# Performance work log

Measured on AMD Instinct MI355X. Metric: run time of the kernel, lower is better.

The kernel has to match this reference:

```python
"""Hybrid bidirectional encoder trunk (Hymba-style parallel head groups, Conformer macaron FFNs).

Each of DEPTH layers computes:
  x = x + 0.5 * SwiGLU_1(RMSNorm(x))
  h = RMSNorm(x); z = h @ W_in  -> [q | k | v | u | g] column partition
  a = windowed GQA over q,k,v (|t-s| <= 128, ALiBi bias, learned per-head sink logit)
  c = chunked spatial gating: gelu(u) * (W_s RMSNorm(gelu(g)) + b), W_s mixes 128 positions per chunk per head
  x = x + concat(a, c) @ W_out
  x = x + 0.5 * SwiGLU_2(RMSNorm(x))
then a final RMSNorm. The same parameters process two request groups:
  x_prompt (BATCH, SEQ, D_MODEL) -> y_prompt (BATCH, SEQ, D_MODEL)
  x_sample (DEC_BATCH, DEC_SEQ, D_MODEL) -> y_sample (DEC_BATCH, DEC_SEQ, D_MODEL)
"""
import jax, jax.numpy as jnp
from jax import lax

D_MODEL = 1024
BATCH = 2
SEQ = 8192
DEPTH = 2
DEC_BATCH = 8
DEC_SEQ = 2048

HEAD_DIM = 64
N_ATTN_HEADS = 8
N_KV_HEADS = 2
ATTN_WIDTH = N_ATTN_HEADS * HEAD_DIM
KV_WIDTH = N_KV_HEADS * HEAD_DIM
N_GMLP_HEADS = 8
GMLP_WIDTH = N_GMLP_HEADS * HEAD_DIM
MIX_WIDTH = ATTN_WIDTH + GMLP_WIDTH
IN_PROJ_WIDTH = ATTN_WIDTH + 2 * KV_WIDTH + 2 * GMLP_WIDTH
WINDOW = 128
BLOCK = 128
CHUNK = 128
D_FF = 2816
EPS = 1e-6


def rms_norm(x, gain):
    x32 = x.astype(jnp.float32)
    y = x32 * lax.rsqrt(jnp.mean(x32 * x32, axis=-1, keepdims=True) + EPS)
    return (y * gain.astype(jnp.float32)).astype(x.dtype)


def swiglu(x, w_gate, w_up, w_down):
    return (jax.nn.silu(x @ w_gate) * (x @ w_up)) @ w_down


def windowed_gqa(q, k, v, sink, slopes):
    b, s = q.shape[0], q.shape[1]
    nb = s // BLOCK
    g = N_ATTN_HEADS // N_KV_HEADS
    qb = q.reshape(b, nb, BLOCK, N_KV_HEADS, g, HEAD_DIM)

    def band(t):
        tp = jnp.pad(t, ((0, 0), (BLOCK, BLOCK), (0, 0), (0, 0)))
        tp = tp.reshape(b, nb + 2, BLOCK, N_KV_HEADS, HEAD_DIM)
        return jnp.concatenate([tp[:, :-2], tp[:, 1:-1], tp[:, 2:]], axis=2)

    kb, vb = band(k), band(v)
    scores = jnp.einsum('bnqkgd,bnskd->bnkgqs', qb, kb).astype(jnp.float32) * (HEAD_DIM ** -0.5)
    qi = jnp.arange(BLOCK)[:, None]
    kj = jnp.arange(3 * BLOCK)[None, :]
    rel = kj - BLOCK - qi
    kpos = (jnp.arange(nb) * BLOCK)[:, None, None] - BLOCK + kj[None]
    valid = (jnp.abs(rel) <= WINDOW)[None] & (kpos >= 0) & (kpos < s)
    dist = jnp.abs(rel).astype(jnp.float32)
    alibi = -slopes.astype(jnp.float32).reshape(N_KV_HEADS, g)[:, :, None, None] * dist
    scores = jnp.where(valid[None, :, None, None], scores + alibi[None, None], -jnp.inf)
    sink_l = sink.astype(jnp.float32).reshape(N_KV_HEADS, g)[None, None, :, :, None, None]
    m = jnp.maximum(jnp.max(scores, axis=-1, keepdims=True), sink_l)
    p = jnp.exp(scores - m)
    denom = jnp.sum(p, axis=-1, keepdims=True) + jnp.exp(sink_l - m)
    probs = (p / denom).astype(v.dtype)
    out = jnp.einsum('bnkgqs,bnskd->bnqkgd', probs, vb)
    return out.reshape(b, s, ATTN_WIDTH)


def chunked_spatial_gating(u, gv, v_gain, w_s, b_s):
    b, s = u.shape[0], u.shape[1]
    nc = s // CHUNK
    u = jax.nn.gelu(u)
    gv = jax.nn.gelu(gv)
    gh = gv.reshape(b, s, N_GMLP_HEADS, HEAD_DIM)
    gh = rms_norm(gh, v_gain.reshape(N_GMLP_HEADS, HEAD_DIM))
    gh = gh.reshape(b, nc, CHUNK, N_GMLP_HEADS, HEAD_DIM)
    mixed = jnp.einsum('hts,bnshd->bnthd', w_s.astype(gh.dtype), gh)
    mixed = mixed + b_s.T.astype(gh.dtype)[None, None, :, :, None]
    out = u.reshape(b, nc, CHUNK, N_GMLP_HEADS, HEAD_DIM) * mixed
    return out.reshape(b, s, GMLP_WIDTH)


def trunk(x, norm_ffn1, w1_gate, w1_up, w1_down, norm_mix, w_in, sink, gmlp_v_gain,
          w_spatial, b_spatial, w_out, norm_ffn2, w2_gate, w2_up, w2_down, norm_final):
    b, s, _ = x.shape
    slopes = 2.0 ** (-8.0 * jnp.arange(1, N_ATTN_HEADS + 1, dtype=jnp.float32) / N_ATTN_HEADS)
    o1 = ATTN_WIDTH
    o2 = o1 + KV_WIDTH
    o3 = o2 + KV_WIDTH
    o4 = o3 + GMLP_WIDTH
    for l in range(DEPTH):
        h = rms_norm(x, norm_ffn1[l])
        x = x + 0.5 * swiglu(h, w1_gate[l], w1_up[l], w1_down[l])
        h = rms_norm(x, norm_mix[l])
        z = h @ w_in[l]
        q = z[..., :o1].reshape(b, s, N_ATTN_HEADS, HEAD_DIM)
        k = z[..., o1:o2].reshape(b, s, N_KV_HEADS, HEAD_DIM)
        v = z[..., o2:o3].reshape(b, s, N_KV_HEADS, HEAD_DIM)
        u = z[..., o3:o4]
        gv = z[..., o4:]
        a = windowed_gqa(q, k, v, sink[l], slopes)
        c = chunked_spatial_gating(u, gv, gmlp_v_gain[l], w_spatial[l], b_spatial[l])
        x = x + jnp.concatenate([a, c], axis=-1) @ w_out[l]
        h = rms_norm(x, norm_ffn2[l])
        x = x + 0.5 * swiglu(h, w2_gate[l], w2_up[l], w2_down[l])
    return rms_norm(x, norm_final)


def setup_inputs(seed: int = 0) -> dict:
    key = jax.random.key(seed)
    ks = jax.random.split(key, 20)
    f32 = jnp.float32

    def nrm(k, shape, scale):
        return jax.random.normal(k, shape, f32) * scale

    def gain(k, shape):
        return jnp.ones(shape, f32) + 0.02 * jax.random.normal(k, shape, f32)

    return {
        "x_prompt": jax.random.normal(ks[0], (BATCH, SEQ, D_MODEL), f32),
        "x_sample": jax.random.normal(ks[1], (DEC_BATCH, DEC_SEQ, D_MODEL), f32),
        "norm_ffn1": gain(ks[2], (DEPTH, D_MODEL)),
        "w1_gate": nrm(ks[3], (DEPTH, D_MODEL, D_FF), D_MODEL ** -0.5),
        "w1_up": nrm(ks[4], (DEPTH, D_MODEL, D_FF), D_MODEL ** -0.5),
        "w1_down": nrm(ks[5], (DEPTH, D_FF, D_MODEL), D_FF ** -0.5),
        "norm_mix": gain(ks[6], (DEPTH, D_MODEL)),
        "w_in": nrm(ks[7], (DEPTH, D_MODEL, IN_PROJ_WIDTH), D_MODEL ** -0.5),
        "sink": nrm(ks[8], (DEPTH, N_ATTN_HEADS), 0.5),
        "gmlp_v_gain": gain(ks[9], (DEPTH, GMLP_WIDTH)),
        "w_spatial": nrm(ks[10], (DEPTH, N_GMLP_HEADS, CHUNK, CHUNK), CHUNK ** -0.5),
        "b_spatial": gain(ks[11], (DEPTH, N_GMLP_HEADS, CHUNK)),
        "w_out": nrm(ks[12], (DEPTH, MIX_WIDTH, D_MODEL), MIX_WIDTH ** -0.5),
        "norm_ffn2": gain(ks[13], (DEPTH, D_MODEL)),
        "w2_gate": nrm(ks[14], (DEPTH, D_MODEL, D_FF), D_MODEL ** -0.5),
        "w2_up": nrm(ks[15], (DEPTH, D_MODEL, D_FF), D_MODEL ** -0.5),
        "w2_down": nrm(ks[16], (DEPTH, D_FF, D_MODEL), D_FF ** -0.5),
        "norm_final": gain(ks[17], (D_MODEL,)),
    }


def reference(x_prompt, x_sample, norm_ffn1, w1_gate, w1_up, w1_down, norm_mix, w_in, sink,
              gmlp_v_gain, w_spatial, b_spatial, w_out, norm_ffn2, w2_gate, w2_up, w2_down,
              norm_final):
    y_prompt = trunk(x_prompt, norm_ffn1, w1_gate, w1_up, w1_down, norm_mix, w_in, sink,
                     gmlp_v_gain, w_spatial, b_spatial, w_out, norm_ffn2, w2_gate, w2_up,
                     w2_down, norm_final)
    y_sample = trunk(x_sample, norm_ffn1, w1_gate, w1_up, w1_down, norm_mix, w_in, sink,
                     gmlp_v_gain, w_spatial, b_spatial, w_out, norm_ffn2, w2_gate, w2_up,
                     w2_down, norm_final)
    return (y_prompt, y_sample)
```

## Files before the change

### kernel.hip

```cpp
#define WT_LAST_ONLY 1
#include <hip/hip_runtime.h>
#include <hip/hip_cooperative_groups.h>
#include <cstdio>
#include <cstdint>
#include <cmath>
namespace cg = cooperative_groups;
namespace pg8 {
#define PG8_LAS __attribute__((address_space(3)))
typedef unsigned short bf16_t;
typedef short bf16x8 __attribute__((ext_vector_type(8)));
typedef float f32x4 __attribute__((ext_vector_type(4)));
typedef unsigned u32x4 __attribute__((ext_vector_type(4)));
constexpr int BM = 256, BK = 64, HALF = 128, HTB = HALF * BK * 2  , STAGE_BYTES = 8 * HTB, NXCD = 8, WGM = 8;

__host__ __device__ __forceinline__ int lds_byte(int r, int c) { const int st = (r >> 4) * 2 + (c >> 5), rr = r & 15, cc = c & 31, ob = rr * 64 + cc * 2; return st * 1024 + (ob ^ (((ob >> 9) & 1) << 5)); }
__host__ __device__ __forceinline__ void stage_rc(int b, int& R, int& C) { const int st = b / 1024, sb = b % 1024, swz = sb ^ (((sb >> 9) & 1) << 5); R = (st >> 1) * 16 + swz / 64; C = (st & 1) * 32 + (swz % 64) / 2; }
__host__ __device__ __forceinline__ int perm32(int rho) { const int n = rho >> 4, i = rho & 15; return 8 * (i >> 2) + 4 * n + (i & 3); }

struct Unit { int pm, pn; };
struct Gemm { const bf16_t* A; const bf16_t* Bt; int M, N, K; };

struct StaticOrder {
    int nM, nN, nwg, G, c;
    __host__ __device__ void init(int M, int N, int G_, int c_) { nM = M / BM; nN = N / BM; nwg = nM * nN; G = G_; c = c_; }
    __host__ __device__ bool next(int i, Unit& u) const {
        const long L = (long)i * G + c; if (L >= nwg) return false;
        int wgid = (int)L; { const int q = nwg / NXCD, r = nwg % NXCD, xcd = wgid % NXCD, off = wgid / NXCD; wgid = (xcd < r ? xcd * (q + 1) : r * (q + 1) + (xcd - r) * q) + off; }
        const int nig = WGM * nN, gid = wgid / nig, fm = gid * WGM, gsz = (nM - fm) < WGM ? (nM - fm) : WGM;
        u.pm = fm + ((wgid % nig) % gsz); u.pn = (wgid % nig) / gsz; return true;
    }
    __device__ __forceinline__ void a_ready(const Unit&) const {}
    __device__ __forceinline__ void done(const Unit&) const {}
};

__device__ __forceinline__ unsigned cvt_pk_bf16(float lo, float hi) { unsigned r; asm volatile("v_cvt_pk_bf16_f32 %0, %1, %2" : "=v"(r) : "v"(lo), "v"(hi)); return r; }
typedef float f32x2 __attribute__((ext_vector_type(2)));
constexpr float RMS_EPS = 1e-6f;
__device__ __forceinline__ int opaque_v(int v) { asm volatile("" : "+v"(v)); return v; }
constexpr float K_LOG2E = 1.4426950408889634f;
__device__ __forceinline__ float fast_exp2(float x) { return __builtin_amdgcn_exp2f(x); }
__device__ __forceinline__ float fast_rcp(float x) { return __builtin_amdgcn_rcpf(x); }
__device__ __forceinline__ float silu_f(float g) { return g * fast_rcp(1.0f + fast_exp2(-K_LOG2E * g)); }
__device__ __forceinline__ float gelu_tanh_f(float v) { const float t = v * (1.0f + 0.044715f * v * v); return v * fast_rcp(1.0f + fast_exp2(-2.3022081978f * t)); }
typedef unsigned long long ss_t;
constexpr float SS_SCALE = 1048576.0f;
__device__ __forceinline__ ss_t ss_fix(float s) { return (ss_t)(s * SS_SCALE + 0.5f); }
__device__ __forceinline__ float rs_of(ss_t v) { return __builtin_amdgcn_rsqf((float)v * (1.0f / (1024.0f * SS_SCALE)) + RMS_EPS); }
__device__ __forceinline__ float row_rs(const ss_t* ss, int row) { return __builtin_amdgcn_rsqf((float)ss[row] * (1.0f / (1024.0f * SS_SCALE)) + RMS_EPS); }

#ifndef EPI_WT
#define EPI_WT 1
#endif
#ifndef WT_LAST_ONLY
#define WT_LAST_ONLY 0
#endif
#define WT_SEL(last) (WT_LAST_ONLY ? (last) : true)
__device__ __forceinline__ void store16_out(bf16_t* base, size_t nbytes, size_t elem_off, u32x4 w, bool wt) {
    if (EPI_WT && wt) { const __amdgpu_buffer_rsrc_t rs = __builtin_amdgcn_make_buffer_rsrc((void*)base, (short)0, (int)nbytes, 0x00020000);
        __builtin_amdgcn_raw_buffer_store_b128(w, rs, (unsigned)(elem_off * 2), 0,   16); }
    else *(u32x4*)(base + elem_off) = w;
}
__device__ __forceinline__ f32x2 swiglu_pk(f32x2 ag, f32x2 au, float rsn, float rs2) {
    const f32x2 t = ag * rsn; f32x2 e; e.x = fast_exp2(t.x); e.y = fast_exp2(t.y);
    const f32x2 den = e + 1.0f; f32x2 r; r.x = fast_rcp(den.x); r.y = fast_rcp(den.y);
    return ((ag * au) * rs2) * r;
}
struct EpiSwiglu {
    static constexpr bool PERM = true, AFTER_DRAIN = false;
    bf16_t* H; int ldh; const ss_t* ss;
    __device__ __forceinline__ void operator()(const f32x4 (&acc)[2][2][4][2], const Unit& u, int wr, int wc, int fr, int fq, bool last) const {
        const int row0 = u.pm * BM + wr * 64 + fr, col0 = u.pn * HALF + wc * 32 + 8 * fq;
        ss_t sv[2][4];
#pragma unroll
        for (int ai = 0; ai < 2; ++ai)
#pragma unroll
            for (int m = 0; m < 4; ++m) sv[ai][m] = ss[row0 + ai * HALF + m * 16];
#pragma unroll
        for (int ai = 0; ai < 2; ++ai)
#pragma unroll
            for (int m = 0; m < 4; ++m) {
                const int row = row0 + ai * HALF + m * 16; const float rs = rs_of(sv[ai][m]), rsn = -K_LOG2E * rs, rs2 = rs * rs;
                const f32x4 ag0 = acc[ai][0][m][0], ag1 = acc[ai][0][m][1], au0 = acc[ai][1][m][0], au1 = acc[ai][1][m][1];
                const f32x2 h0 = swiglu_pk((f32x2){ag0[0], ag0[1]}, (f32x2){au0[0], au0[1]}, rsn, rs2), h1 = swiglu_pk((f32x2){ag0[2], ag0[3]}, (f32x2){au0[2], au0[3]}, rsn, rs2);
                const f32x2 h2 = swiglu_pk((f32x2){ag1[0], ag1[1]}, (f32x2){au1[0], au1[1]}, rsn, rs2), h3 = swiglu_pk((f32x2){ag1[2], ag1[3]}, (f32x2){au1[2], au1[3]}, rsn, rs2);
                u32x4 w; w.x = cvt_pk_bf16(h0.x, h0.y); w.y = cvt_pk_bf16(h1.x, h1.y); w.z = cvt_pk_bf16(h2.x, h2.y); w.w = cvt_pk_bf16(h3.x, h3.y);
                store16_out(H, (size_t)32768 * 2816 * 2, (size_t)row * ldh + col0, w, WT_SEL(last));
                asm volatile("" ::: "memory");
            }
    }
};
__device__ __forceinline__ float bfl(unsigned w) { return __builtin_bit_cast(float, w << 16); }
__device__ __forceinline__ float bfh(unsigned w) { return __builtin_bit_cast(float, w & 0xffff0000u); }
struct EpiResid {
    static constexpr bool PERM = true, AFTER_DRAIN = false;
    bf16_t* XB; ss_t* ssn; float scale;
    __device__ __forceinline__ void operator()(const f32x4 (&acc)[2][2][4][2], const Unit& u, int wr, int wc, int fr, int fq, bool last) const {
        const int row0 = u.pm * BM + wr * 64 + fr, col0 = u.pn * BM + wc * 32 + 8 * fq;
#pragma unroll
        for (int ai = 0; ai < 2; ++ai) {
            u32x4 xw[4][2];
#pragma unroll
            for (int m = 0; m < 4; ++m)
#pragma unroll
                for (int bj = 0; bj < 2; ++bj) xw[m][bj] = *(const u32x4*)(XB + (size_t)(row0 + ai * HALF + m * 16) * 1024 + col0 + bj * HALF);
#pragma unroll
            for (int m = 0; m < 4; ++m) {
                const int row = row0 + ai * HALF + m * 16; float s = 0.f;
#pragma unroll
                for (int bj = 0; bj < 2; ++bj) {
                    bf16_t* xp = XB + (size_t)row * 1024 + col0 + bj * HALF;
                    const u32x4 w0 = xw[m][bj];
                    f32x4 x0 = (f32x4){bfl(w0.x), bfh(w0.x), bfl(w0.y), bfh(w0.y)}, x1 = (f32x4){bfl(w0.z), bfh(w0.z), bfl(w0.w), bfh(w0.w)};
                    x0 = x0 + acc[ai][bj][m][0] * scale; x1 = x1 + acc[ai][bj][m][1] * scale;
                    s += (x0[0] * x0[0] + x0[1] * x0[1]) + (x0[2] * x0[2] + x0[3] * x0[3]) + (x1[0] * x1[0] + x1[1] * x1[1]) + (x1[2] * x1[2] + x1[3] * x1[3]);
                    u32x4 w; w.x = cvt_pk_bf16(x0[0], x0[1]); w.y = cvt_pk_bf16(x0[2], x0[3]); w.z = cvt_pk_bf16(x1[0], x1[1]); w.w = cvt_pk_bf16(x1[2], x1[3]);
                    store16_out(XB, (size_t)32768 * 1024 * 2, (size_t)row * 1024 + col0 + bj * HALF, w, WT_SEL(last));
                }
                s += __shfl_xor(s, 16); s += __shfl_xor(s, 32);
                if (fq == 0 && ssn) atomicAdd(ssn + row, ss_fix(s));
            }
            asm volatile("" ::: "memory");
        }
    }
};
struct EpiInProj {
    static constexpr bool PERM = true, AFTER_DRAIN = false;
    bf16_t* Z; const ss_t* ss; const float* vgain;
    __device__ __forceinline__ void operator()(const f32x4 (&acc)[2][2][4][2], const Unit& u, int wr, int wc, int fr, int fq, bool last) const {
        const int row0 = u.pm * BM + wr * 64 + fr, pn = u.pn;
        const int mode = pn < 2 ? 0 : (pn == 2 ? 1 : (pn < 5 ? 2 : 3));
        int colb[2]; f32x4 gv[2][2];
#pragma unroll
        for (int bj = 0; bj < 2; ++bj) {
            colb[bj] = mode == 3 ? 1280 + 64 * (4 * (pn - 5) + wc) + 32 * bj + 8 * fq : 256 * pn + 128 * bj + 32 * wc + 8 * fq;
#pragma unroll
            for (int n = 0; n < 2; ++n) gv[bj][n] = mode == 3 ? *(const f32x4*)(vgain + (colb[bj] - 1280) + 4 * n) : (f32x4){1.f, 1.f, 1.f, 1.f};
        }
        ss_t sv[2][4];
#pragma unroll
        for (int ai = 0; ai < 2; ++ai)
#pragma unroll
            for (int m = 0; m < 4; ++m) sv[ai][m] = ss[row0 + ai * HALF + m * 16];
#pragma unroll
        for (int ai = 0; ai < 2; ++ai)
#pragma unroll
            for (int m = 0; m < 4; ++m) {
                const int row = row0 + ai * HALF + m * 16; const float rs = rs_of(sv[ai][m]);
                f32x4 v[2][2];
#pragma unroll
                for (int bj = 0; bj < 2; ++bj)
#pragma unroll
                    for (int n = 0; n < 2; ++n) v[bj][n] = acc[ai][bj][m][n] * rs;
                if (mode == 0) {
#pragma unroll
                    for (int bj = 0; bj < 2; ++bj)
#pragma unroll
                        for (int n = 0; n < 2; ++n) v[bj][n] = v[bj][n] * (0.125f * K_LOG2E);
                } else if (mode >= 2) {
#pragma unroll
                    for (int bj = 0; bj < 2; ++bj)
#pragma unroll
                        for (int n = 0; n < 2; ++n)
#pragma unroll
                            for (int e = 0; e < 4; ++e) v[bj][n][e] = gelu_tanh_f(v[bj][n][e]);
                    if (mode == 3) {
                        float q = 0.f;
#pragma unroll
                        for (int bj = 0; bj < 2; ++bj)
#pragma unroll
                            for (int n = 0; n < 2; ++n) q += (v[bj][n][0] * v[bj][n][0] + v[bj][n][1] * v[bj][n][1]) + (v[bj][n][2] * v[bj][n][2] + v[bj][n][3] * v[bj][n][3]);
                        q += __shfl_xor(q, 16); q += __shfl_xor(q, 32);
                        const float r2 = __builtin_amdgcn_rsqf(q * (1.0f / 64.0f) + RMS_EPS);
#pragma unroll
                        for (int bj = 0; bj < 2; ++bj)
#pragma unroll
                            for (int n = 0; n < 2; ++n) v[bj][n] = v[bj][n] * r2 * gv[bj][n];
                    }
                }
#pragma unroll
                for (int bj = 0; bj < 2; ++bj) {
                    u32x4 w; w.x = cvt_pk_bf16(v[bj][0][0], v[bj][0][1]); w.y = cvt_pk_bf16(v[bj][0][2], v[bj][0][3]); w.z = cvt_pk_bf16(v[bj][1][0], v[bj][1][1]); w.w = cvt_pk_bf16(v[bj][1][2], v[bj][1][3]);
                    store16_out(Z, (size_t)32768 * 1792 * 2, (size_t)row * 1792 + colb[bj], w, WT_SEL(last));
                }
                asm volatile("" ::: "memory");
            }
    }
};

template <class Epi, class Sched, bool ALIGN_EPI = false, bool SP2 = false>
__device__ __forceinline__ void gemm_phase(PG8_LAS unsigned char* lds, const Gemm g, const Sched& S, const Epi& E) {
    const int tid = opaque_v((int)threadIdx.x), wid = __builtin_amdgcn_readfirstlane(tid >> 6), lane = tid & 63, wr = wid >> 2, wc = wid & 3, fr = lane & 15, fq = lane >> 4;
    const int K = g.K, nt = K / BK;
    unsigned voffA[2], voffB[2];
#pragma unroll
    for (int i = 0; i < 2; ++i) { int R, C; stage_rc(tid * 16 + i * 8192, R, C); const int Rb = Epi::PERM ? ((R & ~31) + perm32(R & 31)) : R;
        voffA[i] = (unsigned)(R * K + C) * 2u; voffB[i] = (unsigned)(Rb * K + C) * 2u; }
    const size_t kstep = (size_t)(BK * 2);
    const size_t hstep = (size_t)HALF * K * 2;
    const size_t tstep = 2 * hstep;
    const unsigned ldsw = (unsigned)wid * 1024u;
    const int aoff = lds_byte(wr * 64 + fr, fq * 8), boff = lds_byte(wc * 32 + fr, fq * 8);
#define PG8_SA(b, h) (((b) * 2 + (h)) * HTB)
#define PG8_SB(b, h) ((4 + (b) * 2 + (h)) * HTB)
#define PG8_STAGE(bufoff, gbase, voff) do { _Pragma("unroll") for (int _i = 0; _i < 2; ++_i) \
        __builtin_amdgcn_global_load_lds((const unsigned*)((const char*)(gbase) + (voff)[_i]), (PG8_LAS unsigned*)(lds + (bufoff) + ldsw + _i * 8192), 16, 0, 0); } while (0)
#define PG8_LDA(dst, b, h) do { _Pragma("unroll") for (int m = 0; m < 4; ++m) _Pragma("unroll") for (int k = 0; k < 2; ++k) dst[m][k] = *(const PG8_LAS bf16x8*)(lds + PG8_SA(b, h) + aoff + m * 2048 + k * 1024); } while (0)
#define PG8_LDB(dst, b, h) do { _Pragma("unroll") for (int n = 0; n < 2; ++n) _Pragma("unroll") for (int k = 0; k < 2; ++k) dst[n][k] = *(const PG8_LAS bf16x8*)(lds + PG8_SB(b, h) + boff + n * 2048 + k * 1024); } while (0)
#define PG8_MMA(ai, bj, At, Bt) do { __builtin_amdgcn_s_setprio(1); _Pragma("unroll") for (int m = 0; m < 4; ++m) _Pragma("unroll") for (int n = 0; n < 2; ++n) _Pragma("unroll") for (int k = 0; k < 2; ++k) \
        acc[ai][bj][m][n] = __builtin_amdgcn_mfma_f32_16x16x32_bf16(Bt[n][k], At[m][k], acc[ai][bj][m][n], 0, 0, 0); __builtin_amdgcn_s_setprio(0); } while (0)
#define PG8_WAIT_V(n) asm volatile("s_waitcnt vmcnt(" #n ")" ::: "memory")
#define PG8_WAIT_L(n) asm volatile("s_waitcnt lgkmcnt(" #n ")" ::: "memory")
#define PG8_BAR __builtin_amdgcn_s_barrier()
#define PG8_SCHED __builtin_amdgcn_sched_barrier(0)
    Unit cur, nxt; int ui = 0;
    if (!S.next(0, cur)) return;
    f32x4 acc[2][2][4][2];
#pragma unroll
    for (int a = 0; a < 2; ++a)
#pragma unroll
        for (int b = 0; b < 2; ++b)
#pragma unroll
            for (int m = 0; m < 4; ++m)
#pragma unroll
                for (int n = 0; n < 2; ++n) acc[a][b][m][n] = (f32x4){0.f, 0.f, 0.f, 0.f};
    bf16x8 At[4][2], B0[2][2], B1[2][2];
    const char* cA = (const char*)g.A + (size_t)cur.pm * tstep; const char* cB = (const char*)g.Bt + (size_t)cur.pn * tstep;
    S.a_ready(cur);
    if constexpr (SP2) {
        PG8_STAGE(PG8_SB(0, 0), cB, voffB); PG8_STAGE(PG8_SB(0, 1), cB + hstep, voffB); PG8_STAGE(PG8_SA(0, 0), cA, voffA); PG8_STAGE(PG8_SA(0, 1), cA + hstep, voffA);
        if (wr == 1) PG8_BAR;
        PG8_WAIT_V(2); PG8_BAR;
        PG8_STAGE(PG8_SB(1, 0), cB + kstep, voffB); PG8_STAGE(PG8_SA(1, 0), cA + kstep, voffA); PG8_STAGE(PG8_SB(1, 1), cB + hstep + kstep, voffB);
        PG8_WAIT_V(6); PG8_BAR;
    } else {
        PG8_STAGE(PG8_SB(0, 0), cB, voffB); PG8_STAGE(PG8_SA(0, 0), cA, voffA); PG8_STAGE(PG8_SB(0, 1), cB + hstep, voffB); PG8_STAGE(PG8_SA(0, 1), cA + hstep, voffA);
        if (wr == 1) PG8_BAR;
        PG8_WAIT_V(4); PG8_BAR;
        PG8_STAGE(PG8_SB(1, 0), cB + kstep, voffB); PG8_STAGE(PG8_SA(1, 0), cA + kstep, voffA); PG8_STAGE(PG8_SB(1, 1), cB + hstep + kstep, voffB);
        PG8_WAIT_V(6); PG8_BAR;
    }
    for (;;) {
        const bool has_next = S.next(ui + 1, nxt);
        const char* nA = has_next ? (const char*)g.A + (size_t)nxt.pm * tstep : cA; const char* nB = has_next ? (const char*)g.Bt + (size_t)nxt.pn * tstep : cB;
        for (int t = 0; t < nt; t += 2) {
            const bool last = (t == nt - 2);
            const char* a1 = cA + (size_t)(t + 1) * kstep;
            const char* a2 = last ? nA : cA + (size_t)(t + 2) * kstep; const char* b2 = last ? nB : cB + (size_t)(t + 2) * kstep;
            const char* a3 = a2 + kstep; const char* b3 = b2 + kstep;
            if (last && has_next) S.a_ready(nxt);
            if constexpr (SP2) {
            PG8_LDB(B0, 0, 0); PG8_LDB(B1, 0, 1); PG8_SCHED; PG8_LDA(At, 0, 0); PG8_STAGE(PG8_SA(1, 1), a1 + hstep, voffA);
            PG8_WAIT_V(8); PG8_WAIT_L(0); PG8_BAR; PG8_MMA(0, 0, At, B0); PG8_MMA(0, 1, At, B1); PG8_BAR; PG8_SCHED;
            PG8_LDA(At, 0, 1); PG8_STAGE(PG8_SB(0, 0), b2, voffB); PG8_STAGE(PG8_SB(0, 1), b2 + hstep, voffB); PG8_STAGE(PG8_SA(0, 0), a2, voffA);
            PG8_WAIT_V(8); PG8_WAIT_L(0); PG8_BAR; PG8_MMA(1, 0, At, B0); PG8_MMA(1, 1, At, B1); PG8_BAR; PG8_SCHED;
            PG8_LDB(B0, 1, 0); PG8_LDB(B1, 1, 1); PG8_SCHED; PG8_LDA(At, 1, 0); PG8_STAGE(PG8_SA(0, 1), a2 + hstep, voffA);
            PG8_WAIT_V(8); PG8_WAIT_L(0); PG8_BAR; PG8_MMA(0, 0, At, B0); PG8_MMA(0, 1, At, B1); PG8_BAR; PG8_SCHED;
            PG8_LDA(At, 1, 1); PG8_STAGE(PG8_SB(1, 0), b3, voffB); PG8_STAGE(PG8_SB(1, 1), b3 + hstep, voffB); PG8_STAGE(PG8_SA(1, 0), a3, voffA);
            PG8_WAIT_V(8); PG8_WAIT_L(0); PG8_BAR; PG8_MMA(1, 0, At, B0); PG8_MMA(1, 1, At, B1); PG8_BAR; PG8_SCHED;
            } else {
            PG8_LDB(B0, 0, 0); PG8_SCHED; PG8_LDA(At, 0, 0); PG8_STAGE(PG8_SA(1, 1), a1 + hstep, voffA);
            PG8_WAIT_L(8); PG8_BAR; PG8_WAIT_L(0); PG8_MMA(0, 0, At, B0); PG8_BAR; PG8_SCHED;
            PG8_LDB(B1, 0, 1); PG8_STAGE(PG8_SB(0, 0), b2, voffB);
            PG8_BAR; PG8_WAIT_L(0); PG8_MMA(0, 1, At, B1); PG8_BAR;
            PG8_LDA(At, 0, 1); PG8_STAGE(PG8_SA(0, 0), a2, voffA);
            PG8_BAR; PG8_WAIT_L(0); PG8_MMA(1, 0, At, B0); PG8_BAR; PG8_SCHED;
            PG8_STAGE(PG8_SB(0, 1), b2 + hstep, voffB);
            PG8_WAIT_V(6); PG8_BAR; PG8_MMA(1, 1, At, B1); PG8_BAR;
            PG8_LDB(B0, 1, 0); PG8_SCHED; PG8_LDA(At, 1, 0); PG8_STAGE(PG8_SA(0, 1), a2 + hstep, voffA);
            PG8_WAIT_L(8); PG8_BAR; PG8_WAIT_L(0); PG8_MMA(0, 0, At, B0); PG8_BAR; PG8_SCHED;
            PG8_LDB(B1, 1, 1); PG8_STAGE(PG8_SB(1, 0), b3, voffB);
            PG8_BAR; PG8_WAIT_L(0); PG8_MMA(0, 1, At, B1); PG8_BAR;
            PG8_LDA(At, 1, 1); PG8_STAGE(PG8_SA(1, 0), a3, voffA);
            PG8_BAR; PG8_WAIT_L(0); PG8_MMA(1, 0, At, B0); PG8_BAR; PG8_SCHED;
            PG8_STAGE(PG8_SB(1, 1), b3 + hstep, voffB);
            PG8_WAIT_V(6); PG8_BAR; PG8_MMA(1, 1, At, B1); PG8_BAR;
            }
        }
        if constexpr (ALIGN_EPI) { if (wr == 0) PG8_BAR; }
        if constexpr (!Epi::AFTER_DRAIN) { E(acc, cur, wr, wc, fr, fq, !has_next); S.done(cur); }
        if (!has_next) break;
#pragma unroll
        for (int a = 0; a < 2; ++a)
#pragma unroll
            for (int b = 0; b < 2; ++b)
#pragma unroll
                for (int m = 0; m < 4; ++m)
#pragma unroll
                    for (int n = 0; n < 2; ++n) acc[a][b][m][n] = (f32x4){0.f, 0.f, 0.f, 0.f};
        cur = nxt; cA = nA; cB = nB; ++ui;
        if constexpr (ALIGN_EPI) { if (wr == 1) PG8_BAR; }
    }
    PG8_WAIT_V(0);
    if constexpr (!ALIGN_EPI) { if (wr == 0) PG8_BAR; }
    PG8_BAR;
    if constexpr (Epi::AFTER_DRAIN) { E.fused(acc, cur, wr, wc, fr, fq, lds, wid, lane); S.done(cur); }
#undef PG8_SA
#undef PG8_SB
#undef PG8_STAGE
#undef PG8_LDA
#undef PG8_LDB
#undef PG8_MMA
#undef PG8_WAIT_V
#undef PG8_WAIT_L
#undef PG8_BAR
#undef PG8_SCHED
}
}

#ifndef PH_MASK
#define PH_MASK 127
#endif
#ifndef N_LAYER
#define N_LAYER 2
#endif
constexpr int NWAVES = 8;
constexpr int TOK = 32768, TOKP = 16384, DM = 1024, FF = 2816, NIN = 1792, NLAYER = N_LAYER, NBLK = TOK / 128;
constexpr size_t WS_SS = 0;
constexpr size_t WS_W = 2u << 20;
constexpr size_t W_GU1 = 0, W_D1 = W_GU1 + (size_t)2 * FF * DM * 2, W_IN = W_D1 + (size_t)DM * FF * 2, W_OUT = W_IN + (size_t)NIN * DM * 2,
                 W_GU2 = W_OUT + (size_t)DM * DM * 2, W_D2 = W_GU2 + (size_t)2 * FF * DM * 2, W_BYTES = W_D2 + (size_t)DM * FF * 2;
constexpr size_t WS_XB = WS_W + W_BYTES;
constexpr size_t WS_R1 = WS_XB + (size_t)TOK * DM * 2;
constexpr size_t WS_Z = WS_R1, WS_MIX = WS_R1 + (size_t)TOK * NIN * 2, WS_H = WS_R1;
constexpr size_t WS_WSB = WS_R1 + (size_t)TOK * FF * 2;
constexpr size_t WS_END = WS_WSB + (size_t)NLAYER * 8 * 128 * 128 * 2;
static_assert(WS_MIX + (size_t)TOK * DM * 2 == WS_WSB && WS_XB % 256 == 0 && WS_R1 % 256 == 0, "d_ws map");
constexpr int LDSCTL_OFF = 147456 - 256;
constexpr size_t WS_BAR = 0x1D0000, WS_BAR_BYTES = 16384;
constexpr int LDS_BYTES = 147456;

#define LAS __attribute__((address_space(3)))
typedef unsigned short bf16;
typedef unsigned v4u __attribute__((ext_vector_type(4)));
typedef unsigned v2u __attribute__((ext_vector_type(2)));
typedef float f32x4 __attribute__((ext_vector_type(4)));
typedef short bf16x8 __attribute__((ext_vector_type(8)));
typedef short s16x4 __attribute__((ext_vector_type(4)));
typedef short v4i16_t __attribute__((ext_vector_type(4)));
#define LDS_WAIT() asm volatile("s_waitcnt lgkmcnt(0)" ::: "memory")
typedef float f32x2_t __attribute__((ext_vector_type(2)));
typedef __bf16 bf16x2_t __attribute__((ext_vector_type(2)));
__device__ __forceinline__ unsigned pk2(float lo, float hi) { f32x2_t v = {lo, hi}; bf16x2_t b = __builtin_convertvector(v, bf16x2_t); return __builtin_bit_cast(unsigned, b); }
__device__ __forceinline__ float bf_lo(unsigned w) { return __builtin_bit_cast(float, w << 16); }
__device__ __forceinline__ float bf_hi(unsigned w) { return __builtin_bit_cast(float, w & 0xffff0000u); }
__device__ __forceinline__ s16x4 vtr(const LAS unsigned char* p) { return __builtin_bit_cast(s16x4, __builtin_amdgcn_ds_read_tr16_b64_v4i16((LAS v4i16_t*)p)); }
__device__ __forceinline__ int opaque(int v) { asm volatile("" : "+s"(v)); return v; }
__device__ __forceinline__ float wave_sum(float v) {
#pragma unroll
    for (int o = 1; o < 64; o <<= 1) v += __shfl_xor(v, o);
    return v;
}

#define XB_TMO      128
#define XB_XCNT(j)  (256  + 64 * (j))
#define XB_XSUB(j)  (1280 + 64 * (j))
#define XB_XGEN(j)  (2304 + 64 * (j))
#define XB_TOP      3328
#define XB_TOPGEN   3392
#define XCD_BAR_WORDS 3456
#define XB_SPIN_CAP (1u << 18)

__device__ __forceinline__ unsigned xb_ld(unsigned* p)              { return __hip_atomic_load(p, __ATOMIC_RELAXED, __HIP_MEMORY_SCOPE_AGENT); }
__device__ __forceinline__ unsigned xb_add(unsigned* p, unsigned v) { return __hip_atomic_fetch_add(p, v, __ATOMIC_RELAXED, __HIP_MEMORY_SCOPE_AGENT); }
__device__ __forceinline__ unsigned xb_xcc_id() { return (unsigned)__builtin_amdgcn_s_getreg((3 << 11) | 20) & 0xFu; }
#define XB_SPIN(cond, bar) do { unsigned _sp = 0; while (cond) { __builtin_amdgcn_s_sleep(1); \
    if ((++_sp & 255u) == 0u) { if (xb_ld(&(bar)[XB_TMO])) break; if (_sp > XB_SPIN_CAP) { atomicAdd(&(bar)[XB_TMO], 1u); break; } } } } while (0)

struct XcdBarrier {
// ... 20 lines not shown
    nloc = mine > 0u ? mine : 1u; nx = cnt > 0u ? cnt : 1u;
}

__device__ __forceinline__ void xcd_barrier(const XcdBarrier& b) {
    asm volatile("s_waitcnt vmcnt(0)" ::: "memory");
    __syncthreads();
    if (threadIdx.x == 0) {
        unsigned* bar = b.bar;
        __builtin_amdgcn_s_waitcnt(0);
        unsigned nloc = b.st[0], nx = b.st[1];
        if (nloc == 0u) { xcd_barrier_complete(bar, b.x, nloc, nx); b.st[0] = nloc; b.st[1] = nx; }
        const unsigned old = xb_add(&bar[XB_XSUB(b.x)], 1u);
        const unsigned gen = old / nloc;
        if (old + 1u == (gen + 1u) * nloc) {
            __builtin_amdgcn_fence(__ATOMIC_RELEASE, "agent");
            asm volatile("s_waitcnt vmcnt(0)" ::: "memory");
            const unsigned og = xb_add(&bar[XB_TOP], 1u);
            const unsigned tg = og / nx;
            if (og + 1u == (tg + 1u) * nx) xb_add(&bar[XB_TOPGEN], 1u);
            else XB_SPIN(xb_ld(&bar[XB_TOPGEN]) == tg, bar);
            __builtin_amdgcn_fence(__ATOMIC_ACQUIRE, "agent");
            xb_add(&bar[XB_XGEN(b.x)], 1u);
            asm volatile("s_waitcnt vmcnt(0)" ::: "memory");
        } else {
            XB_SPIN(xb_ld(&bar[XB_XGEN(b.x)]) == gen, bar);
            __builtin_amdgcn_fence(__ATOMIC_ACQUIRE, "agent");
            asm volatile("s_waitcnt vmcnt(0)" ::: "memory");
        }
    }
    __syncthreads();
}

struct Args {
    const float *x_prompt, *x_sample, *norm_ffn1, *w1_gate, *w1_up, *w1_down, *norm_mix, *w_in, *sink, *vgain, *w_sp, *b_sp, *w_out, *norm_ffn2, *w2_gate, *w2_up, *w2_down, *norm_final;
    float* out; unsigned char* ws;
};

typedef const __attribute__((address_space(4))) Args* KArgs;
__device__ __forceinline__ KArgs kargs() { const __attribute__((address_space(4))) void* p = (const __attribute__((address_space(4))) void*)__builtin_amdgcn_kernarg_segment_ptr(); asm volatile("" : "+s"(p)); return (KArgs)p; }
__device__ __forceinline__ void conv_item(const float* W, int ldn, int K, const float* gain, bf16* WT, int dst_row0, int src_col0, int k0, LAS float* scr, int lane) {
    f32x4 v[8]; float g[8];
#pragma unroll
    for (int i = 0; i < 8; ++i) { const int kk = 8 * i + (lane >> 3); v[i] = *(const f32x4*)(W + (size_t)(k0 + kk) * ldn + src_col0 + 4 * (lane & 7)); g[i] = gain ? gain[k0 + kk] : 1.0f; }
#pragma unroll
    for (int i = 0; i < 8; ++i) { const int kk = 8 * i + (lane >> 3); LAS float* s = scr + kk * 33 + 4 * (lane & 7); s[0] = v[i][0] * g[i]; s[1] = v[i][1] * g[i]; s[2] = v[i][2] * g[i]; s[3] = v[i][3] * g[i]; }
    LDS_WAIT(); asm volatile("" ::: "memory");
    const int c = lane & 7;
#pragma unroll
    for (int j = 0; j < 4; ++j) { const int n = (lane >> 3) + 8 * j; const LAS float* s = scr + (8 * c) * 33 + n;
        v4u o; o.x = pk2(s[0 * 33], s[1 * 33]); o.y = pk2(s[2 * 33], s[3 * 33]); o.z = pk2(s[4 * 33], s[5 * 33]); o.w = pk2(s[6 * 33], s[7 * 33]);
        *(v4u*)(WT + (size_t)(dst_row0 + n) * K + k0 + 8 * c) = o; }
    LDS_WAIT(); asm volatile("" ::: "memory");
}
__device__ __forceinline__ void convert_layer(KArgs a, int l, LAS unsigned char* lds, int gw, int NGW, int wave, int lane) {
    LAS float* scr = (LAS float*)(lds + wave * 16384);
    bf16* Wb = l == 0 ? (bf16*)(a->ws + WS_W) : (bf16*)a->out;
    constexpr int I_GU = (2 * FF / 32) * (DM / 64), I_D = (DM / 32) * (FF / 64), I_IN = (NIN / 32) * (DM / 64), I_OUT = (DM / 32) * (DM / 64);
    constexpr int NITEMS = 2 * I_GU + 2 * I_D + I_IN + I_OUT;
    for (int it = gw; it < NITEMS; it += NGW) {
        int r = it; const float* src; const float* gain = nullptr; int ldn, K, nblk; size_t dsto; int kind;
        const float *gsrc = nullptr, *usrc = nullptr;
        if (r < I_GU) { kind = 1; gsrc = a->w1_gate + (size_t)l * DM * FF; usrc = a->w1_up + (size_t)l * DM * FF; gain = a->norm_ffn1 + l * DM; ldn = FF; K = DM; nblk = 2 * FF / 32; dsto = W_GU1; }
        else if ((r -= I_GU) < I_D) { kind = 0; gsrc = a->w1_down + (size_t)l * DM * FF; ldn = DM; K = FF; nblk = DM / 32; dsto = W_D1; }
        else if ((r -= I_D) < I_IN) { kind = 2; gsrc = a->w_in + (size_t)l * DM * NIN; gain = a->norm_mix + l * DM; ldn = NIN; K = DM; nblk = NIN / 32; dsto = W_IN; }
        else if ((r -= I_IN) < I_OUT) { kind = 0; gsrc = a->w_out + (size_t)l * DM * DM; ldn = DM; K = DM; nblk = DM / 32; dsto = W_OUT; }
        else if ((r -= I_OUT) < I_GU) { kind = 1; gsrc = a->w2_gate + (size_t)l * DM * FF; usrc = a->w2_up + (size_t)l * DM * FF; gain = a->norm_ffn2 + l * DM; ldn = FF; K = DM; nblk = 2 * FF / 32; dsto = W_GU2; }
        else { r -= I_GU; kind = 0; gsrc = a->w2_down + (size_t)l * DM * FF; ldn = DM; K = FF; nblk = DM / 32; dsto = W_D2; }
        const int kb = r / nblk, nb = r % nblk; int sc0 = 32 * nb; src = gsrc;
        if (kind == 1) { const int pn = nb >> 3, lb = nb & 7; src = lb < 4 ? gsrc : usrc; sc0 = 128 * pn + 32 * (lb & 3); }
        else if (kind == 2 && nb >= 40) { const int t = nb - 40, pnl = t >> 3, lb = t & 7, bj = lb >> 2, wc = lb & 3; sc0 = 1280 + 64 * (4 * pnl + wc) + 32 * bj; }
        conv_item(src, ldn, K, gain, (bf16*)((unsigned char*)Wb + dsto), 32 * nb, sc0, 64 * kb, scr, lane);
    }
}

constexpr int KS_STRIDE = 144;
constexpr int KS_BYTES = 384 * KS_STRIDE;
constexpr int TAB_OFF = 2 * KS_BYTES, TAB_N = 388, TAB_ZERO = 196;
static_assert(TAB_OFF + 4 * 4 * TAB_N * 4 <= LDSCTL_OFF, "LDS map");
constexpr int GS_STRIDE = 1040;
static_assert(128 * GS_STRIDE <= LDSCTL_OFF, "LDS map");
__device__ __forceinline__ void mixer_phase(KArgs a, int l, LAS unsigned char* lds, int G, int bid, int tid, int wave, int lane) {
    const bf16* Z = (const bf16*)(a->ws + WS_Z); bf16* MIX = (bf16*)(a->ws + WS_MIX);
    const int fr = lane & 15, fq = lane >> 4, tq = fr >> 2, tp = fr & 3;
    LAS unsigned char* Ks = lds; LAS unsigned char* Vs = lds + KS_BYTES; LAS unsigned char* Gs = lds;
#pragma unroll 1
    for (int blk = bid; blk < NBLK; blk += G) {
        const int sb = blk < 128 ? (blk & ~63) : (blk & ~15), se = sb + (blk < 128 ? 64 : 16);
        const bool has_prev = blk > sb, has_next = blk + 1 < se;
#ifndef MIX_NO_ATT
#ifndef REP_ATT
#define REP_ATT 1
#endif
#pragma unroll 1
        for (int kvh2 = 0; kvh2 < 2 * REP_ATT; ++kvh2) { const int kvh = kvh2 & 1;
            __syncthreads();
#pragma unroll
            for (int i = 0; i < 6; ++i) {
                const int id = tid + 512 * i, kj = id >> 3, c = id & 7, kb = kj >> 7;
                const bool ok = kb == 1 || (kb == 0 ? has_prev : has_next);
                v4u kv = (v4u){0u, 0u, 0u, 0u}, vv = (v4u){0u, 0u, 0u, 0u};
                if (ok) { const bf16* zr = Z + (size_t)(128 * (blk - 1) + kj) * NIN + 64 * kvh + 8 * c; kv = *(const v4u*)(zr + 512); vv = *(const v4u*)(zr + 640); }
                *(LAS v4u*)(Ks + kj * KS_STRIDE + c * 16) = kv; *(LAS v4u*)(Vs + kj * KS_STRIDE + c * 16) = vv;
            }
            for (int e = tid; e < 4 * 4 * TAB_N; e += 512) {
                const int hd = e / (4 * TAB_N), k = (e / TAB_N) & 3, i = e % TAB_N, rel = i + k - TAB_ZERO, ad = rel < 0 ? -rel : rel;
                const float sl = __builtin_amdgcn_exp2f(-(float)(kvh * 4 + hd + 1)) * pg8::K_LOG2E;
                ((LAS float*)(lds + TAB_OFF))[e] = ad <= 128 ? -sl * (float)ad : -INFINITY;
            }
            __syncthreads();
            {
                const int hq = kvh * 4 + (wave >> 1), half = wave & 1;
                const float sinkl = a->sink[l * 8 + hq] * pg8::K_LOG2E;
// ... 130 lines not shown
#define GRID_SYNC1() do { XcdBarrier b_ = bar; b_.x = (unsigned)opaque((int)bar.x); xcd_barrier(b_); } while (0)
#ifdef DUP_SYNC
#define GRID_SYNC() do { GRID_SYNC1(); GRID_SYNC1(); } while (0)
#else
#define GRID_SYNC() GRID_SYNC1()
#endif
__global__ void __launch_bounds__(NWAVES * 64, 2) fwd_megakernel(Args a) {
    extern __shared__ __attribute__((aligned(16))) unsigned char lds_raw[];
    LAS unsigned char* lds = (LAS unsigned char*)lds_raw;
    cg::grid_group grid = cg::this_grid();
    const int tid = threadIdx.x, lane = tid & 63, wave = __builtin_amdgcn_readfirstlane(tid >> 6);
    const int G = gridDim.x, bid = blockIdx.x;
    const int vcu = (G % 8 == 0) ? (bid % 8) * (G / 8) + bid / 8 : bid;
    const int gw = vcu * NWAVES + wave, NGW = G * NWAVES;
    if (tid < 64) ((LAS unsigned*)(lds + LDSCTL_OFF))[tid] = 0u;
    __syncthreads();
    const XcdBarrier bar = xcd_barrier_post((unsigned*)(kargs()->ws + WS_BAR), (volatile LAS unsigned*)(lds + LDSCTL_OFF));
    grid.sync();
#define KA (kargs())
#define X (KA->out)
#define SS ((pg8::ss_t*)(KA->ws + WS_SS))
#define XB ((bf16*)(KA->ws + WS_XB))
#define Wb (l == 0 ? (bf16*)(KA->ws + WS_W) : (bf16*)KA->out)
#define Hb ((bf16*)(KA->ws + WS_H))
#define Zb ((bf16*)(KA->ws + WS_Z))
#define MIXb ((bf16*)(KA->ws + WS_MIX))

    { bf16* xb_ = XB; pg8::ss_t* ss_ = SS; const float* xp_ = KA->x_prompt; const float* xs_ = KA->x_sample;
    for (int r0 = gw; r0 < TOK; r0 += 4 * NGW) {
        f32x4 v[4][4];
#pragma unroll
        for (int q = 0; q < 4; ++q) { const int r = r0 + q * NGW; const float* src = r < TOKP ? xp_ + (size_t)r * DM : xs_ + (size_t)(r - TOKP) * DM;
#pragma unroll
            for (int j = 0; j < 4; ++j) v[q][j] = *(const f32x4*)(src + 256 * j + 4 * lane); }
#pragma unroll
        for (int q = 0; q < 4; ++q) { const int r = r0 + q * NGW; float s = 0.f;
#pragma unroll
            for (int j = 0; j < 4; ++j) { const f32x4 x = v[q][j]; v2u w; w.x = pk2(x[0], x[1]); w.y = pk2(x[2], x[3]); *(v2u*)(xb_ + (size_t)r * DM + 256 * j + 4 * lane) = w;
                s += (x[0] * x[0] + x[1] * x[1]) + (x[2] * x[2] + x[3] * x[3]); }
            s = wave_sum(s);
            if (lane == 0) ss_[r] = pg8::ss_fix(s); }
    }
    for (int i = bid * 512 + tid; i < 6 * TOK; i += G * 512) ss_[TOK + i] = 0ull; }
    {
        const float* wsp_ = KA->w_sp; v4u* wsb_ = (v4u*)(KA->ws + WS_WSB);
        for (int e = bid * 512 + tid; e < NLAYER * 8 * 32 * 64; e += G * 512) {
            const int ln = e & 63, f = e >> 6, c = f & 3, tb = (f >> 2) & 7, lh = f >> 5;
            const float* wp = wsp_ + ((size_t)lh * 128 + 16 * tb + (ln & 15)) * 128 + 32 * c + 8 * (ln >> 4);
            const f32x4 w0 = *(const f32x4*)wp, w1 = *(const f32x4*)(wp + 4);
            v4u o; o.x = pk2(w0[0], w0[1]); o.y = pk2(w0[2], w0[3]); o.z = pk2(w1[0], w1[1]); o.w = pk2(w1[2], w1[3]);
            wsb_[e] = o;
        }
    }
    convert_layer(kargs(), 0, lds, gw, NGW, wave, lane);
    convert_layer(kargs(), 1, lds, gw, NGW, wave, lane);
    GRID_SYNC();

    for (int l = 0; l < NLAYER; ++l) {
        #define ssA (SS + (size_t)(3 * l) * TOK)
#define ssB (SS + (size_t)(3 * l + 1) * TOK)
#define ssC (SS + (size_t)(3 * l + 2) * TOK)
#define ssD (SS + (size_t)(3 * l + 3) * TOK)
        if (PH_MASK & 1) { pg8::Gemm g{XB, (const bf16*)((unsigned char*)Wb + W_GU1), TOK, 2 * FF, DM}; pg8::StaticOrder S; S.init(TOK, 2 * FF, G, opaque(bid));
          pg8::EpiSwiglu E{Hb, FF, ssA};
#ifdef DUP_PA
          pg8::gemm_phase<pg8::EpiSwiglu, pg8::StaticOrder, true, true>(lds, g, S, E); __syncthreads();
#endif
          pg8::gemm_phase<pg8::EpiSwiglu, pg8::StaticOrder, true, true>(lds, g, S, E); }
        GRID_SYNC();
        if (PH_MASK & 2) { pg8::Gemm g{Hb, (const bf16*)((unsigned char*)Wb + W_D1), TOK, DM, FF}; pg8::StaticOrder S; S.init(TOK, DM, G, opaque(bid));
          pg8::EpiResid E{XB, ssB, 0.5f};
#ifdef DUP_PB
          { pg8::EpiResid E0{XB, nullptr, 0.0f}; pg8::gemm_phase<pg8::EpiResid, pg8::StaticOrder, true, true>(lds, g, S, E0); __syncthreads(); }
#endif
          pg8::gemm_phase<pg8::EpiResid, pg8::StaticOrder, true, true>(lds, g, S, E); }
        GRID_SYNC();
        if (PH_MASK & 4) { pg8::Gemm g{XB, (const bf16*)((unsigned char*)Wb + W_IN), TOK, NIN, DM}; pg8::StaticOrder S; S.init(TOK, NIN, G, opaque(bid));
          pg8::EpiInProj E{Zb, ssB, KA->vgain + l * 512};
          pg8::gemm_phase<pg8::EpiInProj, pg8::StaticOrder, true, true>(lds, g, S, E); }
        GRID_SYNC();
#ifdef MIXER_COPY
        if (PH_MASK & 8) { for (size_t i = (size_t)bid * 512 + threadIdx.x; i < (size_t)TOK * 128; i += (size_t)G * 512) { const size_t r = i >> 7, c = i & 127; *(v4u*)(MIXb + r * DM + 8 * c) = *(const v4u*)(Zb + r * NIN + 8 * c); } }
#else
        if (PH_MASK & 8) { const int t_ = pg8::opaque_v((int)threadIdx.x); mixer_phase(kargs(), l, lds, G, opaque(vcu), t_, __builtin_amdgcn_readfirstlane(t_ >> 6), t_ & 63); }
#ifdef DUP_PD
        { const int t_ = pg8::opaque_v((int)threadIdx.x); mixer_phase(kargs(), l, lds, G, opaque(vcu), t_, __builtin_amdgcn_readfirstlane(t_ >> 6), t_ & 63); }
#endif
#endif
        GRID_SYNC();
        if (PH_MASK & 16) { pg8::Gemm g{MIXb, (const bf16*)((unsigned char*)Wb + W_OUT), TOK, DM, DM}; pg8::StaticOrder S; S.init(TOK, DM, G, opaque(bid));
          pg8::EpiResid E{XB, ssC, 1.0f};
#ifdef DUP_PB
          { pg8::EpiResid E0{XB, nullptr, 0.0f}; pg8::gemm_phase<pg8::EpiResid, pg8::StaticOrder, true, true>(lds, g, S, E0); __syncthreads(); }
#endif
          pg8::gemm_phase<pg8::EpiResid, pg8::StaticOrder, true, true>(lds, g, S, E); }
        GRID_SYNC();
        if (PH_MASK & 32) { pg8::Gemm g{XB, (const bf16*)((unsigned char*)Wb + W_GU2), TOK, 2 * FF, DM}; pg8::StaticOrder S; S.init(TOK, 2 * FF, G, opaque(bid));
          pg8::EpiSwiglu E{Hb, FF, ssC};
#ifdef DUP_PA
          pg8::gemm_phase<pg8::EpiSwiglu, pg8::StaticOrder, true, true>(lds, g, S, E); __syncthreads();
#endif
          pg8::gemm_phase<pg8::EpiSwiglu, pg8::StaticOrder, true, true>(lds, g, S, E); }
        GRID_SYNC();
        if (PH_MASK & 64) { pg8::Gemm g{Hb, (const bf16*)((unsigned char*)Wb + W_D2), TOK, DM, FF}; pg8::StaticOrder S; S.init(TOK, DM, G, opaque(bid));
          pg8::EpiResid E{XB, ssD, 0.5f};
#ifdef DUP_PB
          { pg8::EpiResid E0{XB, nullptr, 0.0f}; pg8::gemm_phase<pg8::EpiResid, pg8::StaticOrder, true, true>(lds, g, S, E0); __syncthreads(); }
#endif
          pg8::gemm_phase<pg8::EpiResid, pg8::StaticOrder, true, true>(lds, g, S, E); }
        GRID_SYNC();
    }
    {
        const int t_ = pg8::opaque_v((int)threadIdx.x), lane = t_ & 63, gw = opaque(vcu) * NWAVES + __builtin_amdgcn_readfirstlane(t_ >> 6);
        const pg8::ss_t* ssF = SS + (size_t)6 * TOK; const bf16* xb_ = XB; float* out_ = X;
        f32x4 gn[4];
#pragma unroll
        for (int j = 0; j < 4; ++j) gn[j] = *(const f32x4*)(KA->norm_final + 256 * j + 4 * lane);
        for (int r0 = gw; r0 < TOK; r0 += 4 * NGW) {
            v2u w[4][4]; pg8::ss_t sv[4];
#pragma unroll
            for (int q = 0; q < 4; ++q) { const int r = r0 + q * NGW; sv[q] = ssF[r];
#pragma unroll
                for (int j = 0; j < 4; ++j) w[q][j] = *(const v2u*)(xb_ + (size_t)r * DM + 256 * j + 4 * lane); }
#pragma unroll
            for (int q = 0; q < 4; ++q) { const int r = r0 + q * NGW; const float rs = pg8::rs_of(sv[q]);
#pragma unroll
                for (int j = 0; j < 4; ++j) { const f32x4 v = (f32x4){bf_lo(w[q][j].x), bf_hi(w[q][j].x), bf_lo(w[q][j].y), bf_hi(w[q][j].y)}; *(f32x4*)(out_ + (size_t)r * DM + 256 * j + 4 * lane) = v * rs * gn[j]; } }
        }
    }
}
#undef KA
#undef X
// ... 33 lines not shown
```

Baseline: 2.584 ms.

## Defer part of layer-1 weight conversion into layer-0 in-proj phase slack

Splits the layer-1 weight conversion so the first L1_CUT items are converted by workgroups 128..255 after the layer-0 in-projection GEMM, before its grid sync. The remainder is still converted in the prologue. The aim is to shorten the serial prologue by using idle time on blocks that finish the in-proj phase early. It also removes the buffer-store epilogue path (store16_out with the 0x00020000 resource flag) and goes back to plain 128-bit global stores. That changes the cache behaviour of epilogue writes and could cost performance.

```diff
diff --git a/kernel.hip b/kernel.hip
--- a/kernel.hip
+++ b/kernel.hip
@@ -1,4 +1,3 @@
-#define WT_LAST_ONLY 1
 #include <hip/hip_runtime.h>
 #include <hip/hip_cooperative_groups.h>
 #include <cstdio>
@@ -48,18 +47,6 @@
 __device__ __forceinline__ float rs_of(ss_t v) { return __builtin_amdgcn_rsqf((float)v * (1.0f / (1024.0f * SS_SCALE)) + RMS_EPS); }
 __device__ __forceinline__ float row_rs(const ss_t* ss, int row) { return __builtin_amdgcn_rsqf((float)ss[row] * (1.0f / (1024.0f * SS_SCALE)) + RMS_EPS); }
 
-#ifndef EPI_WT
-#define EPI_WT 1
-#endif
-#ifndef WT_LAST_ONLY
-#define WT_LAST_ONLY 0
-#endif
-#define WT_SEL(last) (WT_LAST_ONLY ? (last) : true)
-__device__ __forceinline__ void store16_out(bf16_t* base, size_t nbytes, size_t elem_off, u32x4 w, bool wt) {
-    if (EPI_WT && wt) { const __amdgpu_buffer_rsrc_t rs = __builtin_amdgcn_make_buffer_rsrc((void*)base, (short)0, (int)nbytes, 0x00020000);
-        __builtin_amdgcn_raw_buffer_store_b128(w, rs, (unsigned)(elem_off * 2), 0,   16); }
-    else *(u32x4*)(base + elem_off) = w;
-}
 __device__ __forceinline__ f32x2 swiglu_pk(f32x2 ag, f32x2 au, float rsn, float rs2) {
     const f32x2 t = ag * rsn; f32x2 e; e.x = fast_exp2(t.x); e.y = fast_exp2(t.y);
     const f32x2 den = e + 1.0f; f32x2 r; r.x = fast_rcp(den.x); r.y = fast_rcp(den.y);
@@ -68,7 +55,7 @@
 struct EpiSwiglu {
     static constexpr bool PERM = true, AFTER_DRAIN = false;
     bf16_t* H; int ldh; const ss_t* ss;
-    __device__ __forceinline__ void operator()(const f32x4 (&acc)[2][2][4][2], const Unit& u, int wr, int wc, int fr, int fq, bool last) const {
+    __device__ __forceinline__ void operator()(const f32x4 (&acc)[2][2][4][2], const Unit& u, int wr, int wc, int fr, int fq) const {
         const int row0 = u.pm * BM + wr * 64 + fr, col0 = u.pn * HALF + wc * 32 + 8 * fq;
         ss_t sv[2][4];
 #pragma unroll
@@ -84,7 +71,7 @@
                 const f32x2 h0 = swiglu_pk((f32x2){ag0[0], ag0[1]}, (f32x2){au0[0], au0[1]}, rsn, rs2), h1 = swiglu_pk((f32x2){ag0[2], ag0[3]}, (f32x2){au0[2], au0[3]}, rsn, rs2);
                 const f32x2 h2 = swiglu_pk((f32x2){ag1[0], ag1[1]}, (f32x2){au1[0], au1[1]}, rsn, rs2), h3 = swiglu_pk((f32x2){ag1[2], ag1[3]}, (f32x2){au1[2], au1[3]}, rsn, rs2);
                 u32x4 w; w.x = cvt_pk_bf16(h0.x, h0.y); w.y = cvt_pk_bf16(h1.x, h1.y); w.z = cvt_pk_bf16(h2.x, h2.y); w.w = cvt_pk_bf16(h3.x, h3.y);
-                store16_out(H, (size_t)32768 * 2816 * 2, (size_t)row * ldh + col0, w, WT_SEL(last));
+                *(u32x4*)(H + (size_t)row * ldh + col0) = w;
                 asm volatile("" ::: "memory");
             }
     }
@@ -94,7 +81,7 @@
 struct EpiResid {
     static constexpr bool PERM = true, AFTER_DRAIN = false;
     bf16_t* XB; ss_t* ssn; float scale;
-    __device__ __forceinline__ void operator()(const f32x4 (&acc)[2][2][4][2], const Unit& u, int wr, int wc, int fr, int fq, bool last) const {
+    __device__ __forceinline__ void operator()(const f32x4 (&acc)[2][2][4][2], const Unit& u, int wr, int wc, int fr, int fq) const {
         const int row0 = u.pm * BM + wr * 64 + fr, col0 = u.pn * BM + wc * 32 + 8 * fq;
 #pragma unroll
         for (int ai = 0; ai < 2; ++ai) {
@@ -114,7 +101,7 @@
                     x0 = x0 + acc[ai][bj][m][0] * scale; x1 = x1 + acc[ai][bj][m][1] * scale;
                     s += (x0[0] * x0[0] + x0[1] * x0[1]) + (x0[2] * x0[2] + x0[3] * x0[3]) + (x1[0] * x1[0] + x1[1] * x1[1]) + (x1[2] * x1[2] + x1[3] * x1[3]);
                     u32x4 w; w.x = cvt_pk_bf16(x0[0], x0[1]); w.y = cvt_pk_bf16(x0[2], x0[3]); w.z = cvt_pk_bf16(x1[0], x1[1]); w.w = cvt_pk_bf16(x1[2], x1[3]);
-                    store16_out(XB, (size_t)32768 * 1024 * 2, (size_t)row * 1024 + col0 + bj * HALF, w, WT_SEL(last));
+                    *(u32x4*)xp = w;
                 }
                 s += __shfl_xor(s, 16); s += __shfl_xor(s, 32);
                 if (fq == 0 && ssn) atomicAdd(ssn + row, ss_fix(s));
@@ -126,7 +113,7 @@
 struct EpiInProj {
     static constexpr bool PERM = true, AFTER_DRAIN = false;
     bf16_t* Z; const ss_t* ss; const float* vgain;
-    __device__ __forceinline__ void operator()(const f32x4 (&acc)[2][2][4][2], const Unit& u, int wr, int wc, int fr, int fq, bool last) const {
+    __device__ __forceinline__ void operator()(const f32x4 (&acc)[2][2][4][2], const Unit& u, int wr, int wc, int fr, int fq) const {
         const int row0 = u.pm * BM + wr * 64 + fr, pn = u.pn;
         const int mode = pn < 2 ? 0 : (pn == 2 ? 1 : (pn < 5 ? 2 : 3));
         int colb[2]; f32x4 gv[2][2];
@@ -180,7 +167,7 @@
 #pragma unroll
                 for (int bj = 0; bj < 2; ++bj) {
                     u32x4 w; w.x = cvt_pk_bf16(v[bj][0][0], v[bj][0][1]); w.y = cvt_pk_bf16(v[bj][0][2], v[bj][0][3]); w.z = cvt_pk_bf16(v[bj][1][0], v[bj][1][1]); w.w = cvt_pk_bf16(v[bj][1][2], v[bj][1][3]);
-                    store16_out(Z, (size_t)32768 * 1792 * 2, (size_t)row * 1792 + colb[bj], w, WT_SEL(last));
+                    *(u32x4*)(Z + (size_t)row * 1792 + colb[bj]) = w;
                 }
                 asm volatile("" ::: "memory");
             }
@@ -277,7 +264,7 @@
             }
         }
         if constexpr (ALIGN_EPI) { if (wr == 0) PG8_BAR; }
-        if constexpr (!Epi::AFTER_DRAIN) { E(acc, cur, wr, wc, fr, fq, !has_next); S.done(cur); }
+        if constexpr (!Epi::AFTER_DRAIN) { E(acc, cur, wr, wc, fr, fq); S.done(cur); }
         if (!has_next) break;
 #pragma unroll
         for (int a = 0; a < 2; ++a)
@@ -314,6 +301,9 @@
 #define N_LAYER 2
 #endif
 constexpr int NWAVES = 8;
+#ifndef L1_CUT
+#define L1_CUT 7168
+#endif
 constexpr int TOK = 32768, TOKP = 16384, DM = 1024, FF = 2816, NIN = 1792, NLAYER = N_LAYER, NBLK = TOK / 128;
 constexpr size_t WS_SS = 0;
 constexpr size_t WS_W = 2u << 20;
@@ -440,12 +430,13 @@
         *(v4u*)(WT + (size_t)(dst_row0 + n) * K + k0 + 8 * c) = o; }
     LDS_WAIT(); asm volatile("" ::: "memory");
 }
-__device__ __forceinline__ void convert_layer(KArgs a, int l, LAS unsigned char* lds, int gw, int NGW, int wave, int lane) {
+__device__ __forceinline__ void convert_layer(KArgs a, int l, LAS unsigned char* lds, int gw, int NGW, int wave, int lane, int it_lo, int it_hi) {
     LAS float* scr = (LAS float*)(lds + wave * 16384);
     bf16* Wb = l == 0 ? (bf16*)(a->ws + WS_W) : (bf16*)a->out;
     constexpr int I_GU = (2 * FF / 32) * (DM / 64), I_D = (DM / 32) * (FF / 64), I_IN = (NIN / 32) * (DM / 64), I_OUT = (DM / 32) * (DM / 64);
     constexpr int NITEMS = 2 * I_GU + 2 * I_D + I_IN + I_OUT;
-    for (int it = gw; it < NITEMS; it += NGW) {
+    const int it_end = it_hi < NITEMS ? it_hi : NITEMS;
+    for (int it = it_lo + gw; it < it_end; it += NGW) {
         int r = it; const float* src; const float* gain = nullptr; int ldn, K, nblk; size_t dsto; int kind;
         const float *gsrc = nullptr, *usrc = nullptr;
         if (r < I_GU) { kind = 1; gsrc = a->w1_gate + (size_t)l * DM * FF; usrc = a->w1_up + (size_t)l * DM * FF; gain = a->norm_ffn1 + l * DM; ldn = FF; K = DM; nblk = 2 * FF / 32; dsto = W_GU1; }
@@ -682,8 +673,9 @@
             wsb_[e] = o;
         }
     }
-    convert_layer(kargs(), 0, lds, gw, NGW, wave, lane);
-    convert_layer(kargs(), 1, lds, gw, NGW, wave, lane);
+    const int l1_cut = (G == 256) ? L1_CUT : 0;
+    convert_layer(kargs(), 0, lds, gw, NGW, wave, lane, 0, 1 << 30);
+    convert_layer(kargs(), 1, lds, gw, NGW, wave, lane, l1_cut, 1 << 30);
     GRID_SYNC();
 
     for (int l = 0; l < NLAYER; ++l) {
@@ -708,6 +700,9 @@
         if (PH_MASK & 4) { pg8::Gemm g{XB, (const bf16*)((unsigned char*)Wb + W_IN), TOK, NIN, DM}; pg8::StaticOrder S; S.init(TOK, NIN, G, opaque(bid));
           pg8::EpiInProj E{Zb, ssB, KA->vgain + l * 512};
           pg8::gemm_phase<pg8::EpiInProj, pg8::StaticOrder, true, true>(lds, g, S, E); }
+        if (l == 0 && G == 256 && bid >= 128) {
+          const int t_ = pg8::opaque_v((int)threadIdx.x), w_ = __builtin_amdgcn_readfirstlane(t_ >> 6);
+          convert_layer(kargs(), 1, lds, (opaque(bid) - 128) * NWAVES + w_, 128 * NWAVES, w_, t_ & 63, 0, L1_CUT); }
         GRID_SYNC();
 #ifdef MIXER_COPY
         if (PH_MASK & 8) { for (size_t i = (size_t)bid * 512 + threadIdx.x; i < (size_t)TOK * 128; i += (size_t)G * 512) { const size_t r = i >> 7, c = i & 127; *(v4u*)(MIXb + r * DM + 8 * c) = *(const v4u*)(Zb + r * NIN + 8 * c); } }
```

Result: no change. 2.551 ms (-1.2%).
